# Kernel tuning notes

Hardware: AMD Instinct MI355X
Metric: run time of the kernel (lower is better)

The kernel has to match this reference:

```python
"""Two-layer hybrid decoder trunk with parallel head-group token mixing.

Each layer runs a macaron SwiGLU FFN pair around one parallel token-mixing sub-layer:
  x = x + 1/2 * SwiGLU_1(RMSNorm(x))
  h = RMSNorm(x); p = h @ W_in   (one combined projection, columns split among head groups)
    group A (8 ch-groups, 512 ch): Conformer conv module: GLU -> causal depthwise conv(31) -> LayerNorm -> swish
    group B (8 heads, 512 ch):     chunked causal spatial gating: u * (tril(W_s) v_chunk + b), chunks of 128
    group C (16 q heads / 4 kv heads, 1024 ch): sliding-window(128) GQA with per-head sinks, partial rotary
  x = x + concat(A, B, C) @ W_out
  x = x + 1/2 * SwiGLU_2(RMSNorm(x))
Final RMSNorm.

Inputs: x (BATCH, SEQ, D_MODEL) float32, positions (BATCH, SEQ) int32, per-layer weights stacked on a
leading DEPTH axis. Output: (BATCH, SEQ, D_MODEL).
"""
import jax, jax.numpy as jnp
from jax import lax

D_MODEL = 2048
BATCH = 4
SEQ = 4096
DEPTH = 2

D_MIX = D_MODEL
HEAD_DIM = 64
N_Q_HEADS = 16
N_KV_HEADS = 4
GQ = N_Q_HEADS // N_KV_HEADS
WINDOW = 128
ATTN_BLOCK = 128
ROT_DIM = HEAD_DIM // 4
ROPE_THETA = 500000.0
CONV_GROUPS = 8
CONV_CH = CONV_GROUPS * HEAD_DIM
CONV_WIDTH = 31
SGU_HEADS = 8
SGU_CH = SGU_HEADS * HEAD_DIM
SGU_CHUNK = 128
D_FF = 5632
FFN_RESIDUAL_WEIGHT = 0.5
NORM_EPS = 1e-5

Q_END = N_Q_HEADS * HEAD_DIM
K_END = Q_END + N_KV_HEADS * HEAD_DIM
V_END = K_END + N_KV_HEADS * HEAD_DIM
CONV_END = V_END + 2 * CONV_CH
IN_COLS = CONV_END + 2 * SGU_CH


def rms_norm(x, g):
    xf = x.astype(jnp.float32)
    y = xf * lax.rsqrt(jnp.mean(xf * xf, axis=-1, keepdims=True) + NORM_EPS)
    return (y * g.astype(jnp.float32)).astype(x.dtype)


def layer_norm(x, g, b):
    xf = x.astype(jnp.float32)
    mu = jnp.mean(xf, axis=-1, keepdims=True)
    xc = xf - mu
    y = xc * lax.rsqrt(jnp.mean(xc * xc, axis=-1, keepdims=True) + NORM_EPS)
    return (y * g.astype(jnp.float32) + b.astype(jnp.float32)).astype(x.dtype)


def swiglu(h, w_in, w_out):
    gu = h @ w_in
    return (jax.nn.silu(gu[..., :D_FF]) * gu[..., D_FF:]) @ w_out


def rope_tables(positions):
    inv_freq = 1.0 / (ROPE_THETA ** (jnp.arange(0, ROT_DIM, 2, dtype=jnp.float32) / ROT_DIM))
    ang = positions.astype(jnp.float32)[..., None] * inv_freq
    return jnp.cos(ang), jnp.sin(ang)


def apply_partial_rope(t, cos, sin):
    half = ROT_DIM // 2
    t1 = t[..., :half].astype(jnp.float32)
    t2 = t[..., half:ROT_DIM].astype(jnp.float32)
    c = cos[:, :, None, :]
    s = sin[:, :, None, :]
    rot = jnp.concatenate([t1 * c - t2 * s, t2 * c + t1 * s], axis=-1).astype(t.dtype)
    return jnp.concatenate([rot, t[..., ROT_DIM:]], axis=-1)


def sliding_window_attention(q, k, v, sinks):
    B, S = q.shape[0], q.shape[1]
    nb = S // ATTN_BLOCK
    qb = q.reshape(B, nb, ATTN_BLOCK, N_KV_HEADS, GQ, HEAD_DIM)

    def with_prev(t):
        tb = t.reshape(B, nb, ATTN_BLOCK, N_KV_HEADS, HEAD_DIM)
        prev = jnp.concatenate([jnp.zeros_like(tb[:, :1]), tb[:, :-1]], axis=1)
        return jnp.concatenate([prev, tb], axis=2)

    kk, vv = with_prev(k), with_prev(v)
    scores = jnp.einsum('bnqhgd,bnkhd->bnhgqk', qb, kk).astype(jnp.float32) * (HEAD_DIM ** -0.5)
    qi = jnp.arange(ATTN_BLOCK)[:, None]
    kj = jnp.arange(2 * ATTN_BLOCK)[None, :]
    dist = qi + ATTN_BLOCK - kj
    band = (dist >= 0) & (dist < WINDOW)
    kpos = jnp.arange(nb)[:, None, None] * ATTN_BLOCK + kj[None] - ATTN_BLOCK
    mask = band[None] & (kpos >= 0)
    scores = jnp.where(mask[None, :, None, None], scores, jnp.float32(-1e30))
    s = sinks.astype(jnp.float32).reshape(N_KV_HEADS, GQ)[None, None, :, :, None, None]
    m = jnp.maximum(jnp.max(scores, axis=-1, keepdims=True), s)
    p = jnp.exp(scores - m)
    p = p / (jnp.sum(p, axis=-1, keepdims=True) + jnp.exp(s - m))
    out = jnp.einsum('bnhgqk,bnkhd->bnqhgd', p.astype(v.dtype), vv)
    return out.reshape(B, S, N_Q_HEADS * HEAD_DIM)


def conv_module(a, dw_w, dw_b, ln_g, ln_b):
    h = a[..., :CONV_CH] * jax.nn.sigmoid(a[..., CONV_CH:])
    hp = jnp.pad(h, ((0, 0), (CONV_WIDTH - 1, 0), (0, 0)))
    y = lax.conv_general_dilated(hp, dw_w[:, None, :].astype(h.dtype), window_strides=(1,),
                                 padding='VALID', dimension_numbers=('NWC', 'WIO', 'NWC'),
                                 feature_group_count=CONV_CH) + dw_b
    return jax.nn.silu(layer_norm(y, ln_g, ln_b))


def spatial_gating(a, ln_g, ln_b, w_s, b_s):
    B, S = a.shape[0], a.shape[1]
    u = a[..., :SGU_CH]
    v = layer_norm(a[..., SGU_CH:], ln_g, ln_b)
    vb = v.reshape(B, S // SGU_CHUNK, SGU_CHUNK, SGU_HEADS, HEAD_DIM)
    causal = jnp.tril(jnp.ones((SGU_CHUNK, SGU_CHUNK), dtype=bool))
    ws = jnp.where(causal[None], w_s, jnp.zeros_like(w_s))
    mixed = jnp.einsum('hts,bnshd->bnthd', ws, vb) + b_s.T[None, None, :, :, None]
    return u * mixed.reshape(B, S, SGU_CH)


def setup_inputs(seed: int = 0) -> dict:
    key = jax.random.key(seed)
    ks = jax.random.split(key, 24)
    L, D, F = DEPTH, D_MODEL, D_FF
    nrm = lambda k, shape, scale: jax.random.normal(k, shape, jnp.float32) * scale
    gain = lambda k, shape: 1.0 + 0.05 * jax.random.normal(k, shape, jnp.float32)
    x = jax.random.normal(ks[0], (BATCH, SEQ, D), jnp.float32)
    offs = jax.random.randint(ks[1], (BATCH, 1), 0, 1024, dtype=jnp.int32)
    positions = (jnp.arange(SEQ, dtype=jnp.int32)[None, :] + offs).astype(jnp.int32)
    return {
        'x': x,
        'positions': positions,
        'norm_ffn1': gain(ks[2], (L, D)),
        'ffn1_w_in': nrm(ks[3], (L, D, 2 * F), D ** -0.5),
        'ffn1_w_out': nrm(ks[4], (L, F, D), F ** -0.5),
        'norm_mix': gain(ks[5], (L, D)),
        'w_in': nrm(ks[6], (L, D, IN_COLS), D ** -0.5),
        'conv_dw_w': nrm(ks[7], (L, CONV_WIDTH, CONV_CH), CONV_WIDTH ** -0.5),
        'conv_dw_b': nrm(ks[8], (L, CONV_CH), 0.02),
        'conv_ln_g': gain(ks[9], (L, CONV_CH)),
        'conv_ln_b': nrm(ks[10], (L, CONV_CH), 0.02),
        'sgu_ln_g': gain(ks[11], (L, SGU_CH)),
        'sgu_ln_b': nrm(ks[12], (L, SGU_CH), 0.02),
        'sgu_w': nrm(ks[13], (L, SGU_HEADS, SGU_CHUNK, SGU_CHUNK), SGU_CHUNK ** -0.5),
        'sgu_b': 1.0 + 0.1 * jax.random.normal(ks[14], (L, SGU_HEADS, SGU_CHUNK), jnp.float32),
        'attn_sinks': nrm(ks[15], (L, N_Q_HEADS), 0.5),
        'w_out': nrm(ks[16], (L, D_MIX, D), D_MIX ** -0.5),
        'norm_ffn2': gain(ks[17], (L, D)),
        'ffn2_w_in': nrm(ks[18], (L, D, 2 * F), D ** -0.5),
        'ffn2_w_out': nrm(ks[19], (L, F, D), F ** -0.5),
        'final_norm': gain(ks[20], (D,)),
    }


def reference(x, positions, norm_ffn1, ffn1_w_in, ffn1_w_out, norm_mix, w_in, conv_dw_w, conv_dw_b,
              conv_ln_g, conv_ln_b, sgu_ln_g, sgu_ln_b, sgu_w, sgu_b, attn_sinks, w_out,
              norm_ffn2, ffn2_w_in, ffn2_w_out, final_norm):
    B, S = x.shape[0], x.shape[1]
    cos, sin = rope_tables(positions)
    for l in range(DEPTH):
        h = rms_norm(x, norm_ffn1[l])
        x = x + FFN_RESIDUAL_WEIGHT * swiglu(h, ffn1_w_in[l], ffn1_w_out[l])
        h = rms_norm(x, norm_mix[l])
        p = h @ w_in[l]
        q = apply_partial_rope(p[..., :Q_END].reshape(B, S, N_Q_HEADS, HEAD_DIM), cos, sin)
        k = apply_partial_rope(p[..., Q_END:K_END].reshape(B, S, N_KV_HEADS, HEAD_DIM), cos, sin)
        v = p[..., K_END:V_END].reshape(B, S, N_KV_HEADS, HEAD_DIM)
        attn = sliding_window_attention(q, k, v, attn_sinks[l])
        conv = conv_module(p[..., V_END:CONV_END], conv_dw_w[l], conv_dw_b[l],
                           conv_ln_g[l], conv_ln_b[l])
        sgu = spatial_gating(p[..., CONV_END:], sgu_ln_g[l], sgu_ln_b[l],
                             sgu_w[l], sgu_b[l])
        x = x + jnp.concatenate([attn, conv, sgu], axis=-1) @ w_out[l]
        h = rms_norm(x, norm_ffn2[l])
        x = x + FFN_RESIDUAL_WEIGHT * swiglu(h, ffn2_w_in[l], ffn2_w_out[l])
    return rms_norm(x, final_norm)
```

## Files before the change

kernel.hip:

```cpp
#include <hip/hip_runtime.h>
#include <hip/hip_cooperative_groups.h>
#include <cstdio>
#include <cstdint>
namespace cg = cooperative_groups;
namespace pg8 {
#define PG8_LAS __attribute__((address_space(3)))
typedef unsigned short bf16_t;
typedef short bf16x8 __attribute__((ext_vector_type(8)));
typedef float f32x4 __attribute__((ext_vector_type(4)));
typedef unsigned u32x4 __attribute__((ext_vector_type(4)));
constexpr int BM = 256, BK = 64, HALF = 128, HTB = HALF * BK * 2  , STAGE_BYTES = 8 * HTB, NXCD = 8, WGM = 8;

__host__ __device__ __forceinline__ int lds_byte(int r, int c) { const int st = (r >> 4) * 2 + (c >> 5), rr = r & 15, cc = c & 31, ob = rr * 64 + cc * 2; return st * 1024 + (ob ^ (((ob >> 9) & 1) << 5)); }
__host__ __device__ __forceinline__ void stage_rc(int b, int& R, int& C) { const int st = b / 1024, sb = b % 1024, swz = sb ^ (((sb >> 9) & 1) << 5); R = (st >> 1) * 16 + swz / 64; C = (st & 1) * 32 + (swz % 64) / 2; }
__host__ __device__ __forceinline__ int perm32(int rho) { const int n = rho >> 4, i = rho & 15; return 8 * (i >> 2) + 4 * n + (i & 3); }

struct Unit { int pm, pn; };
struct Gemm { const bf16_t* A; const bf16_t* Bt; int M, N, K; };

struct StaticOrder {
    int nM, nN, nwg, G, c;
    __host__ __device__ void init(int M, int N, int G_, int c_) { nM = M / BM; nN = N / BM; nwg = nM * nN; G = G_; c = c_; }
    __host__ __device__ bool next(int i, Unit& u) const {
        const long L = (long)i * G + c; if (L >= nwg) return false;
        int wgid = (int)L; { const int q = nwg / NXCD, r = nwg % NXCD, xcd = wgid % NXCD, off = wgid / NXCD; wgid = (xcd < r ? xcd * (q + 1) : r * (q + 1) + (xcd - r) * q) + off; }
        const int nig = WGM * nN, gid = wgid / nig, fm = gid * WGM, gsz = (nM - fm) < WGM ? (nM - fm) : WGM;
        u.pm = fm + ((wgid % nig) % gsz); u.pn = (wgid % nig) / gsz; return true;
    }
    __device__ __forceinline__ void a_ready(const Unit&) const {}
    __device__ __forceinline__ void done(const Unit&) const {}
};

__device__ __forceinline__ unsigned cvt_pk_bf16(float lo, float hi) { unsigned r; asm volatile("v_cvt_pk_bf16_f32 %0, %1, %2" : "=v"(r) : "v"(lo), "v"(hi)); return r; }
typedef float f32x2 __attribute__((ext_vector_type(2)));
template <class Epi, class Sched, bool ALIGN_EPI = false, bool SP2 = false>
__device__ __forceinline__ void gemm_phase(PG8_LAS unsigned char* lds, const Gemm g, const Sched& S, const Epi& E) {
    int tid_ = threadIdx.x; asm volatile("" : "+v"(tid_));
    const int tid = tid_, wid = __builtin_amdgcn_readfirstlane(tid >> 6), lane = tid & 63, wr = wid >> 2, wc = wid & 3, fr = lane & 15, fq = lane >> 4;
    const int K = g.K, nt = K / BK;
    unsigned voffA[2], voffB[2];
#pragma unroll
    for (int i = 0; i < 2; ++i) { int R, C; stage_rc(tid * 16 + i * 8192, R, C); const int Rb = Epi::PERM ? ((R & ~31) + perm32(R & 31)) : R;
        voffA[i] = (unsigned)(R * K + C) * 2u; voffB[i] = (unsigned)(Rb * K + C) * 2u; }
    const size_t kstep = (size_t)(BK * 2);
    const size_t hstep = (size_t)HALF * K * 2;
    const size_t tstep = 2 * hstep;
    const unsigned ldsw = (unsigned)wid * 1024u;
    const int aoff = lds_byte(wr * 64 + fr, fq * 8), boff = lds_byte(wc * 32 + fr, fq * 8);
#define PG8_SA(b, h) (((b) * 2 + (h)) * HTB)
#define PG8_SB(b, h) ((4 + (b) * 2 + (h)) * HTB)
#define PG8_STAGE(bufoff, gbase, voff) do { _Pragma("unroll") for (int _i = 0; _i < 2; ++_i) \
        __builtin_amdgcn_global_load_lds((const unsigned*)((const char*)(gbase) + (voff)[_i]), (PG8_LAS unsigned*)(lds + (bufoff) + ldsw + _i * 8192), 16, 0, 0); } while (0)
#define PG8_LDA(dst, b, h) do { _Pragma("unroll") for (int m = 0; m < 4; ++m) _Pragma("unroll") for (int k = 0; k < 2; ++k) dst[m][k] = *(const PG8_LAS bf16x8*)(lds + PG8_SA(b, h) + aoff + m * 2048 + k * 1024); } while (0)
#define PG8_LDB(dst, b, h) do { _Pragma("unroll") for (int n = 0; n < 2; ++n) _Pragma("unroll") for (int k = 0; k < 2; ++k) dst[n][k] = *(const PG8_LAS bf16x8*)(lds + PG8_SB(b, h) + boff + n * 2048 + k * 1024); } while (0)
#define PG8_MMA(ai, bj, At, Bt) do { __builtin_amdgcn_s_setprio(1); _Pragma("unroll") for (int m = 0; m < 4; ++m) _Pragma("unroll") for (int n = 0; n < 2; ++n) _Pragma("unroll") for (int k = 0; k < 2; ++k) \
        acc[ai][bj][m][n] = __builtin_amdgcn_mfma_f32_16x16x32_bf16(Bt[n][k], At[m][k], acc[ai][bj][m][n], 0, 0, 0); __builtin_amdgcn_s_setprio(0); } while (0)
#define PG8_WAIT_V(n) asm volatile("s_waitcnt vmcnt(" #n ")" ::: "memory")
#define PG8_WAIT_L(n) asm volatile("s_waitcnt lgkmcnt(" #n ")" ::: "memory")
#define PG8_BAR __builtin_amdgcn_s_barrier()
#define PG8_SCHED __builtin_amdgcn_sched_barrier(0)
    Unit cur, nxt; int ui = 0;
    if (!S.next(0, cur)) return;
    f32x4 acc[2][2][4][2];
#pragma unroll
    for (int a = 0; a < 2; ++a)
#pragma unroll
        for (int b = 0; b < 2; ++b)
#pragma unroll
            for (int m = 0; m < 4; ++m)
#pragma unroll
                for (int n = 0; n < 2; ++n) acc[a][b][m][n] = (f32x4){0.f, 0.f, 0.f, 0.f};
    bf16x8 At[4][2], B0[2][2], B1[2][2];
    const char* cA = (const char*)g.A + (size_t)cur.pm * tstep; const char* cB = (const char*)g.Bt + (size_t)cur.pn * tstep;
    S.a_ready(cur);
    if constexpr (SP2) {
        PG8_STAGE(PG8_SB(0, 0), cB, voffB); PG8_STAGE(PG8_SB(0, 1), cB + hstep, voffB); PG8_STAGE(PG8_SA(0, 0), cA, voffA); PG8_STAGE(PG8_SA(0, 1), cA + hstep, voffA);
        if (wr == 1) PG8_BAR;
        PG8_WAIT_V(2); PG8_BAR;
        PG8_STAGE(PG8_SB(1, 0), cB + kstep, voffB); PG8_STAGE(PG8_SA(1, 0), cA + kstep, voffA); PG8_STAGE(PG8_SB(1, 1), cB + hstep + kstep, voffB);
        PG8_WAIT_V(6); PG8_BAR;
    } else {
        PG8_STAGE(PG8_SB(0, 0), cB, voffB); PG8_STAGE(PG8_SA(0, 0), cA, voffA); PG8_STAGE(PG8_SB(0, 1), cB + hstep, voffB); PG8_STAGE(PG8_SA(0, 1), cA + hstep, voffA);
        if (wr == 1) PG8_BAR;
        PG8_WAIT_V(4); PG8_BAR;
        PG8_STAGE(PG8_SB(1, 0), cB + kstep, voffB); PG8_STAGE(PG8_SA(1, 0), cA + kstep, voffA); PG8_STAGE(PG8_SB(1, 1), cB + hstep + kstep, voffB);
        PG8_WAIT_V(6); PG8_BAR;
    }
    for (;;) {
        const bool has_next = S.next(ui + 1, nxt);
        const char* nA = has_next ? (const char*)g.A + (size_t)nxt.pm * tstep : cA; const char* nB = has_next ? (const char*)g.Bt + (size_t)nxt.pn * tstep : cB;
        for (int t = 0; t < nt; t += 2) {
            const bool last = (t == nt - 2);
            const char* a1 = cA + (size_t)(t + 1) * kstep;
            const char* a2 = last ? nA : cA + (size_t)(t + 2) * kstep; const char* b2 = last ? nB : cB + (size_t)(t + 2) * kstep;
            const char* a3 = a2 + kstep; const char* b3 = b2 + kstep;
            if (last && has_next) S.a_ready(nxt);
            if constexpr (SP2) {
            PG8_LDB(B0, 0, 0); PG8_LDB(B1, 0, 1); PG8_SCHED; PG8_LDA(At, 0, 0); PG8_STAGE(PG8_SA(1, 1), a1 + hstep, voffA);
            PG8_WAIT_V(8); PG8_WAIT_L(0); PG8_BAR; PG8_MMA(0, 0, At, B0); PG8_MMA(0, 1, At, B1); PG8_BAR; PG8_SCHED;
            PG8_LDA(At, 0, 1); PG8_STAGE(PG8_SB(0, 0), b2, voffB); PG8_STAGE(PG8_SB(0, 1), b2 + hstep, voffB); PG8_STAGE(PG8_SA(0, 0), a2, voffA);
            PG8_WAIT_V(8); PG8_WAIT_L(0); PG8_BAR; PG8_MMA(1, 0, At, B0); PG8_MMA(1, 1, At, B1); PG8_BAR; PG8_SCHED;
            PG8_LDB(B0, 1, 0); PG8_LDB(B1, 1, 1); PG8_SCHED; PG8_LDA(At, 1, 0); PG8_STAGE(PG8_SA(0, 1), a2 + hstep, voffA);
            PG8_WAIT_V(8); PG8_WAIT_L(0); PG8_BAR; PG8_MMA(0, 0, At, B0); PG8_MMA(0, 1, At, B1); PG8_BAR; PG8_SCHED;
            PG8_LDA(At, 1, 1); PG8_STAGE(PG8_SB(1, 0), b3, voffB); PG8_STAGE(PG8_SB(1, 1), b3 + hstep, voffB); PG8_STAGE(PG8_SA(1, 0), a3, voffA);
            PG8_WAIT_V(8); PG8_WAIT_L(0); PG8_BAR; PG8_MMA(1, 0, At, B0); PG8_MMA(1, 1, At, B1); PG8_BAR; PG8_SCHED;
            } else {
            PG8_LDB(B0, 0, 0); PG8_SCHED; PG8_LDA(At, 0, 0); PG8_STAGE(PG8_SA(1, 1), a1 + hstep, voffA);
            PG8_WAIT_L(8); PG8_BAR; PG8_WAIT_L(0); PG8_MMA(0, 0, At, B0); PG8_BAR; PG8_SCHED;
            PG8_LDB(B1, 0, 1); PG8_STAGE(PG8_SB(0, 0), b2, voffB);
            PG8_BAR; PG8_WAIT_L(0); PG8_MMA(0, 1, At, B1); PG8_BAR;
            PG8_LDA(At, 0, 1); PG8_STAGE(PG8_SA(0, 0), a2, voffA);
            PG8_BAR; PG8_WAIT_L(0); PG8_MMA(1, 0, At, B0); PG8_BAR; PG8_SCHED;
            PG8_STAGE(PG8_SB(0, 1), b2 + hstep, voffB);
            PG8_WAIT_V(6); PG8_BAR; PG8_MMA(1, 1, At, B1); PG8_BAR;
            PG8_LDB(B0, 1, 0); PG8_SCHED; PG8_LDA(At, 1, 0); PG8_STAGE(PG8_SA(0, 1), a2 + hstep, voffA);
            PG8_WAIT_L(8); PG8_BAR; PG8_WAIT_L(0); PG8_MMA(0, 0, At, B0); PG8_BAR; PG8_SCHED;
            PG8_LDB(B1, 1, 1); PG8_STAGE(PG8_SB(1, 0), b3, voffB);
            PG8_BAR; PG8_WAIT_L(0); PG8_MMA(0, 1, At, B1); PG8_BAR;
            PG8_LDA(At, 1, 1); PG8_STAGE(PG8_SA(1, 0), a3, voffA);
            PG8_BAR; PG8_WAIT_L(0); PG8_MMA(1, 0, At, B0); PG8_BAR; PG8_SCHED;
            PG8_STAGE(PG8_SB(1, 1), b3 + hstep, voffB);
            PG8_WAIT_V(6); PG8_BAR; PG8_MMA(1, 1, At, B1); PG8_BAR;
            }
        }
        if constexpr (ALIGN_EPI) { if (wr == 0) PG8_BAR; }
        if constexpr (!Epi::AFTER_DRAIN) { E(acc, cur, wr, wc, fr, fq); S.done(cur); }
        if (!has_next) break;
#pragma unroll
        for (int a = 0; a < 2; ++a)
#pragma unroll
            for (int b = 0; b < 2; ++b)
#pragma unroll
                for (int m = 0; m < 4; ++m)
#pragma unroll
                    for (int n = 0; n < 2; ++n) acc[a][b][m][n] = (f32x4){0.f, 0.f, 0.f, 0.f};
        cur = nxt; cA = nA; cB = nB; ++ui;
        if constexpr (ALIGN_EPI) { if (wr == 1) PG8_BAR; }
    }
    PG8_WAIT_V(0);
    if constexpr (!ALIGN_EPI) { if (wr == 0) PG8_BAR; }
    PG8_BAR;
    if constexpr (Epi::AFTER_DRAIN) { E.fused(acc, cur, wr, wc, fr, fq, lds, wid, lane); S.done(cur); }
#undef PG8_SA
#undef PG8_SB
#undef PG8_STAGE
#undef PG8_LDA
#undef PG8_LDB
#undef PG8_MMA
#undef PG8_WAIT_V
#undef PG8_WAIT_L
#undef PG8_BAR
#undef PG8_SCHED
}
}

#define LAS __attribute__((address_space(3)))
typedef unsigned short bf16;
typedef unsigned v4u __attribute__((ext_vector_type(4)));
typedef unsigned v2u __attribute__((ext_vector_type(2)));
typedef float f32x4 __attribute__((ext_vector_type(4)));
typedef short bf16x8 __attribute__((ext_vector_type(8)));
typedef LAS unsigned char* ldsp;

constexpr int M = 16384, D = 2048, FF = 5632, NFF = 2 * FF, NIN = 3584, PW = 3072, SEQ = 4096;
constexpr float EPS = 1e-5f, LOG2E = 1.4426950408889634f;
constexpr int NTHREADS = 512, NWAVES = 8;
constexpr int LDS_BYTES = 147456;

constexpr size_t MiB = 1u << 20;
constexpr size_t WS_SS = 1 * MiB;
constexpr size_t WS_CS = 2 * MiB;
constexpr size_t WS_W = 4 * MiB;
constexpr size_t WL_F1I = 0, WL_F1O = 44 * MiB, WL_IN = 66 * MiB, WL_OUT = 80 * MiB, WL_F2I = 88 * MiB, WL_F2O = 132 * MiB, WL_SIZE = 154 * MiB;
constexpr size_t WS_XB = WS_W + 2 * WL_SIZE;
constexpr size_t WS_ACT = WS_XB + 64 * MiB;
constexpr size_t WS_P = WS_ACT, WS_MX = WS_ACT + 96 * MiB;
constexpr size_t WS_END = WS_ACT + 176 * MiB;

__device__ __forceinline__ float bflo(unsigned u) { return __uint_as_float(u << 16); }
__device__ __forceinline__ float bfhi(unsigned u) { return __uint_as_float(u & 0xffff0000u); }
__device__ __forceinline__ unsigned pk(float lo, float hi) { return pg8::cvt_pk_bf16(lo, hi); }
__device__ __forceinline__ float wave_sum(float v) {
#pragma unroll
    for (int o = 1; o < 64; o <<= 1) v += __shfl_xor(v, o);
    return v;
}
__device__ __forceinline__ float fast_sigmoid(float x) { return __builtin_amdgcn_rcpf(1.0f + __builtin_amdgcn_exp2f(-x * LOG2E)); }

struct EpiSwiGLU {
    static constexpr bool PERM = true, AFTER_DRAIN = false;
    bf16* O; const float* ss;
    __device__ __forceinline__ void operator()(const f32x4 (&acc)[2][2][4][2], const pg8::Unit& u, int wr, int wc, int fr, int fq) const {
        const int row0 = u.pm * 256 + wr * 64 + fr, col0 = u.pn * 128 + wc * 32 + 8 * fq;
#pragma unroll
        for (int ai = 0; ai < 2; ++ai)
#pragma unroll
            for (int m = 0; m < 4; ++m) {
                const int row = row0 + ai * 128 + m * 16;
                const float r = rsqrtf(ss[row] * (1.0f / D) + EPS);
                float o[8];
#pragma unroll
                for (int n = 0; n < 2; ++n)
#pragma unroll
                    for (int i = 0; i < 4; ++i) { const float g = acc[ai][0][m][n][i] * r, uu = acc[ai][1][m][n][i] * r; o[4 * n + i] = g * fast_sigmoid(g) * uu; }
                v4u w; w.x = pk(o[0], o[1]); w.y = pk(o[2], o[3]); w.z = pk(o[4], o[5]); w.w = pk(o[6], o[7]);
                *(v4u*)(O + (size_t)row * FF + col0) = w;
                if (m & 1) asm volatile("" ::: "memory");
            }
    }
};
struct EpiResid {
    static constexpr bool PERM = true, AFTER_DRAIN = false;
    const float* base; float* out; bf16* xb; float* ss_out; float scale;
    __device__ __forceinline__ void operator()(const f32x4 (&acc)[2][2][4][2], const pg8::Unit& u, int wr, int wc, int fr, int fq) const {
        const int row0 = u.pm * 256 + wr * 64 + fr, col0 = u.pn * 256 + wc * 32 + 8 * fq;
#pragma unroll
        for (int ai = 0; ai < 2; ++ai)
#pragma unroll
            for (int m = 0; m < 4; ++m) {
                const int row = row0 + ai * 128 + m * 16; float sq = 0.f;
#pragma unroll
                for (int bj = 0; bj < 2; ++bj) {
                    const size_t off = (size_t)row * D + col0 + bj * 128;
                    const f32x4 b0 = *(const f32x4*)(base + off), b1 = *(const f32x4*)(base + off + 4);
                    const f32x4 x0 = b0 + acc[ai][bj][m][0] * scale, x1 = b1 + acc[ai][bj][m][1] * scale;
                    *(f32x4*)(out + off) = x0; *(f32x4*)(out + off + 4) = x1;
                    v4u w; w.x = pk(x0[0], x0[1]); w.y = pk(x0[2], x0[3]); w.z = pk(x1[0], x1[1]); w.w = pk(x1[2], x1[3]);
                    *(v4u*)(xb + off) = w;
                    sq += (x0[0] * x0[0] + x0[1] * x0[1]) + (x0[2] * x0[2] + x0[3] * x0[3]) + (x1[0] * x1[0] + x1[1] * x1[1]) + (x1[2] * x1[2] + x1[3] * x1[3]);
                }
                sq += __shfl_xor(sq, 16); sq += __shfl_xor(sq, 32);
                if (fq == 0) unsafeAtomicAdd(ss_out + row, sq);
                asm volatile("" ::: "memory");
            }
    }
};
struct EpiMixIn {
    static constexpr bool PERM = true, AFTER_DRAIN = false;
    bf16* P; const float* ss; const float* cs;
    __device__ __forceinline__ void operator()(const f32x4 (&acc)[2][2][4][2], const pg8::Unit& u, int wr, int wc, int fr, int fq) const {
        const int row0 = u.pm * 256 + wr * 64 + fr, pn = u.pn, lc = wc * 32 + 8 * fq;
#pragma unroll
        for (int ai = 0; ai < 2; ++ai)
#pragma unroll
            for (int m = 0; m < 4; ++m) {
                const int row = row0 + ai * 128 + m * 16;
                const float r = rsqrtf(ss[row] * (1.0f / D) + EPS);
                f32x4 a0 = acc[ai][0][m][0] * r, a1 = acc[ai][0][m][1] * r, b0 = acc[ai][1][m][0] * r, b1 = acc[ai][1][m][1] * r;
                bf16* prow = P + (size_t)row * PW;
                if (pn >= 6 && pn < 10) {
                    float o[8];
#pragma unroll
                    for (int i = 0; i < 4; ++i) { o[i] = a0[i] * fast_sigmoid(b0[i]); o[4 + i] = a1[i] * fast_sigmoid(b1[i]); }
                    v4u w; w.x = pk(o[0], o[1]); w.y = pk(o[2], o[3]); w.z = pk(o[4], o[5]); w.w = pk(o[6], o[7]);
                    *(v4u*)(prow + 1536 + 128 * (pn - 6) + lc) = w;
                } else {
                    if (pn < 5) {
                        if ((wc & 1) == 0) {
                            f32x4 pa0, pa1, pb0, pb1;
#pragma unroll
                            for (int i = 0; i < 4; ++i) { pa0[i] = __shfl_xor(a0[i], 16); pa1[i] = __shfl_xor(a1[i], 16); pb0[i] = __shfl_xor(b0[i], 16); pb1[i] = __shfl_xor(b1[i], 16); }
                            if (fq < 2) {
                                const float* c = cs + (size_t)row * 16;
                                const f32x4 c0 = *(const f32x4*)c, c1 = *(const f32x4*)(c + 4); f32x4 s0 = *(const f32x4*)(c + 8), s1 = *(const f32x4*)(c + 12);
                                if (fq == 0) { s0 = -s0; s1 = -s1; }
                                a0 = a0 * c0 + pa0 * s0; a1 = a1 * c1 + pa1 * s1; b0 = b0 * c0 + pb0 * s0; b1 = b1 * c1 + pb1 * s1;
                            }
                        }
                        if (pn < 4) { a0 = a0 * 0.125f; a1 = a1 * 0.125f; b0 = b0 * 0.125f; b1 = b1 * 0.125f; }
                    }
                    const int cb = (pn <= 5 ? 256 * pn : 256 * pn - 512) + lc;
                    v4u w; w.x = pk(a0[0], a0[1]); w.y = pk(a0[2], a0[3]); w.z = pk(a1[0], a1[1]); w.w = pk(a1[2], a1[3]);
                    *(v4u*)(prow + cb) = w;
                    v4u z; z.x = pk(b0[0], b0[1]); z.y = pk(b0[2], b0[3]); z.z = pk(b1[0], b1[1]); z.w = pk(b1[2], b1[3]);
                    *(v4u*)(prow + cb + 128) = z;
                }
                asm volatile("" ::: "memory");
            }
    }
};

__device__ __forceinline__ void transpose_item(const float* W, int K, int N, const float* g, bf16* WT, int k0, int n0, int sn0, LAS float* scr, int lane) {
#pragma unroll 8
    for (int i = 0; i < 32; ++i) { const int kk = 2 * i + (lane >> 5); float w = W[(size_t)(k0 + kk) * N + sn0 + (lane & 31)]; if (g) w *= g[k0 + kk]; scr[kk * 33 + (lane & 31)] = w; }
    asm volatile("s_waitcnt lgkmcnt(0)" ::: "memory");
    const int c = lane & 7;
#pragma unroll
    for (int j = 0; j < 4; ++j) { const int n = (lane >> 3) + 8 * j; const LAS float* s = scr + (8 * c) * 33 + n;
        v4u o; o.x = pk(s[0 * 33], s[1 * 33]); o.y = pk(s[2 * 33], s[3 * 33]); o.z = pk(s[4 * 33], s[5 * 33]); o.w = pk(s[6 * 33], s[7 * 33]);
        *(v4u*)(WT + (size_t)(n0 + n) * K + k0 + 8 * c) = o; }
    asm volatile("s_waitcnt lgkmcnt(0)" ::: "memory");
}
__device__ __forceinline__ int src_col(int mode, int n0) {
    if (mode == 1) return ((n0 >> 7) & 1) * FF + 128 * (n0 >> 8) + (n0 & 127);
    if (mode == 2) { const int pn = n0 >> 8; if (pn >= 6 && pn < 10) return 1536 + 512 * ((n0 >> 7) & 1) + 128 * (pn - 6) + (n0 & 127); }
    return n0;
}
__device__ __forceinline__ void convert_matrix(const float* W, int K, int N, const float* g, bf16* WT, int mode, int item, LAS float* scr, int lane) {
    const int nblk = N / 32, kb = item / nblk, nb = item % nblk;
    transpose_item(W, K, N, g, WT, 64 * kb, 32 * nb, src_col(mode, 32 * nb), scr, lane);
}

struct Args {
    const float* x; const int* pos;
    const float *norm_ffn1, *ffn1_w_in, *ffn1_w_out, *norm_mix, *w_in, *conv_dw_w, *conv_dw_b, *conv_ln_g, *conv_ln_b, *sgu_ln_g, *sgu_ln_b, *sgu_w, *sgu_b, *attn_sinks, *w_out,
        *norm_ffn2, *ffn2_w_in, *ffn2_w_out, *final_norm;
    float* out; unsigned char* ws;
};

__device__ __forceinline__ void prologue(const Args& a, ldsp lds, int gw, int NGW, int lane, int wave) {
    LAS float* scr = (LAS float*)(lds + wave * 16384);
    constexpr int I_FI = (D / 64) * (NFF / 32), I_FO = (FF / 64) * (D / 32), I_IN = (D / 64) * (NIN / 32), I_OUT = (D / 64) * (D / 32);
    constexpr int I_LAYER = 2 * I_FI + 2 * I_FO + I_IN + I_OUT;
    for (int it = gw; it < 2 * I_LAYER; it += NGW) {
        const int l = it / I_LAYER; int r = it % I_LAYER;
        unsigned char* wl = a.ws + WS_W + (size_t)l * WL_SIZE;
        if (r < I_FI) { convert_matrix(a.ffn1_w_in + (size_t)l * D * NFF, D, NFF, a.norm_ffn1 + l * D, (bf16*)(wl + WL_F1I), 1, r, scr, lane); continue; } r -= I_FI;
        if (r < I_FI) { convert_matrix(a.ffn2_w_in + (size_t)l * D * NFF, D, NFF, a.norm_ffn2 + l * D, (bf16*)(wl + WL_F2I), 1, r, scr, lane); continue; } r -= I_FI;
        if (r < I_IN) { convert_matrix(a.w_in + (size_t)l * D * NIN, D, NIN, a.norm_mix + l * D, (bf16*)(wl + WL_IN), 2, r, scr, lane); continue; } r -= I_IN;
        if (r < I_FO) { convert_matrix(a.ffn1_w_out + (size_t)l * FF * D, FF, D, nullptr, (bf16*)(wl + WL_F1O), 0, r, scr, lane); continue; } r -= I_FO;
        if (r < I_FO) { convert_matrix(a.ffn2_w_out + (size_t)l * FF * D, FF, D, nullptr, (bf16*)(wl + WL_F2O), 0, r, scr, lane); continue; } r -= I_FO;
        convert_matrix(a.w_out + (size_t)l * D * D, D, D, nullptr, (bf16*)(wl + WL_OUT), 0, r, scr, lane);
    }
}

__device__ __forceinline__ void prologue_rows(const Args& a, int gw, int NGW, int lane, int gtid, int NGT) {
    bf16* XB = (bf16*)(a.ws + WS_XB); float* ss0 = (float*)(a.ws + WS_SS);
    for (int m = gw; m < M; m += NGW) {
        const f32x4* xr = (const f32x4*)(a.x + (size_t)m * D) + lane; v2u* o8 = (v2u*)(XB + (size_t)m * D) + lane; float s = 0.f;
#pragma unroll
        for (int j = 0; j < 8; ++j) { const f32x4 v = xr[64 * j]; s += (v[0] * v[0] + v[1] * v[1]) + (v[2] * v[2] + v[3] * v[3]); v2u w; w.x = pk(v[0], v[1]); w.y = pk(v[2], v[3]); o8[64 * j] = w; }
        s = wave_sum(s);
        if (lane == 0) ss0[m] = s;
    }
    for (int i = gtid; i < 6 * M; i += NGT) ss0[M + i] = 0.f;
    float* cs = (float*)(a.ws + WS_CS);
    for (int i = gtid; i < M * 8; i += NGT) {
        const int m = i >> 3, f = i & 7;
        const float invf[8] = {1.0f, 0.193922758102417f, 0.03760603070259094f, 0.00729266507551074f, 0.001414213445968926f, 0.00027424818836152554f, 5.318296462064609e-05f, 1.0313385246263351e-05f};
        float fr_ = invf[0];
#pragma unroll
        for (int k = 1; k < 8; ++k) fr_ = (f == k) ? invf[k] : fr_;
        const float ang = (float)a.pos[m] * fr_;
        double t = (double)ang * 0.15915494309189533577; t -= __builtin_rint(t);
        const float tf = (float)t;
        cs[(size_t)m * 16 + f] = __builtin_amdgcn_cosf(tf); cs[(size_t)m * 16 + 8 + f] = __builtin_amdgcn_sinf(tf);
    }
}

#define MFMA16(a, b, c) __builtin_amdgcn_mfma_f32_16x16x32_bf16(a, b, c, 0, 0, 0)

__device__ __forceinline__ void attn_unit(ldsp lds, const bf16* P, bf16* MX, const float* sinks, int b, int n, int g, int tid) {
    const int lane = tid & 63, wid = tid >> 6, fr = lane & 15, fq = lane >> 4;
    ldsp Kl = lds; ldsp Vl = lds + 36864;
    const int tok0 = b * SEQ + n * 128;
#pragma unroll
    for (int i = 0; i < 4; ++i) {
        const int p = tid + 512 * i, key = p >> 3, ch = p & 7;
        v4u kv = {0u, 0u, 0u, 0u}, vv = {0u, 0u, 0u, 0u};
        if (n > 0 || key >= 128) { const bf16* src = P + (size_t)(tok0 - 128 + key) * PW + 64 * g + 8 * ch; kv = *(const v4u*)(src + 1024); vv = *(const v4u*)(src + 1280); }
        *(LAS v4u*)(Kl + key * 144 + ch * 16) = kv;
#pragma unroll
        for (int j = 0; j < 8; ++j) { const unsigned e = (vv[j >> 1] >> (16 * (j & 1))) & 0xffffu; *(LAS unsigned short*)(Vl + (8 * ch + j) * 528 + key * 2) = (unsigned short)e; }
    }
    __syncthreads();
    const int hq = 4 * g + (wid >> 1), half = wid & 1;
    const float sink = sinks[hq];
    for (int mt = 0; mt < 4; ++mt) {
        const int mp = 4 * half + mt;
        const bf16* qrow = P + (size_t)(tok0 + 16 * mp + fr) * PW + 64 * hq + 8 * fq;
        const bf16x8 q0 = *(const bf16x8*)qrow, q1 = *(const bf16x8*)(qrow + 32);
        f32x4 s[9];
#pragma unroll
        for (int kt = 0; kt < 9; ++kt) {
            ldsp kp = Kl + (16 * (mp + kt) + fr) * 144 + fq * 16;
            const bf16x8 k0 = *(const LAS bf16x8*)kp, k1 = *(const LAS bf16x8*)(kp + 64);
            f32x4 z = {0.f, 0.f, 0.f, 0.f};
            z = MFMA16(k0, q0, z); z = MFMA16(k1, q1, z); s[kt] = z;
        }
#pragma unroll
        for (int i = 0; i < 4; ++i) { if (!(4 * fq + i > fr)) s[0][i] = -1e30f; if (!(4 * fq + i <= fr)) s[8][i] = -1e30f; }
        if (n == 0) {
#pragma unroll
            for (int kt = 0; kt < 8; ++kt) if (mp + kt < 8) s[kt] = (f32x4){-1e30f, -1e30f, -1e30f, -1e30f};
        }
        float mx = sink;
#pragma unroll
        for (int kt = 0; kt < 9; ++kt) mx = fmaxf(mx, fmaxf(fmaxf(s[kt][0], s[kt][1]), fmaxf(s[kt][2], s[kt][3])));
        mx = fmaxf(mx, __shfl_xor(mx, 16)); mx = fmaxf(mx, __shfl_xor(mx, 32));
        float sum = 0.f;
#pragma unroll
        for (int kt = 0; kt < 9; ++kt)
#pragma unroll
            for (int i = 0; i < 4; ++i) { const float p = __builtin_amdgcn_exp2f((s[kt][i] - mx) * LOG2E); s[kt][i] = p; sum += p; }
        sum += __shfl_xor(sum, 16); sum += __shfl_xor(sum, 32);
        sum += __builtin_amdgcn_exp2f((sink - mx) * LOG2E);
        const float inv = 1.0f / sum;
        f32x4 o[4];
#pragma unroll
        for (int nd = 0; nd < 4; ++nd) o[nd] = (f32x4){0.f, 0.f, 0.f, 0.f};
#pragma unroll
        for (int sp = 0; sp < 5; ++sp) {
            const int tA = mp + 2 * sp, tB = (sp < 4) ? tA + 1 : tA;
            v4u pw; pw.x = pk(s[2 * sp][0], s[2 * sp][1]); pw.y = pk(s[2 * sp][2], s[2 * sp][3]);
            const int iB = (sp < 4) ? 2 * sp + 1 : 8;
            if (sp < 4) { pw.z = pk(s[iB][0], s[iB][1]); pw.w = pk(s[iB][2], s[iB][3]); } else { pw.z = 0u; pw.w = 0u; }
            const bf16x8 pf = __builtin_bit_cast(bf16x8, pw);
#pragma unroll
            for (int nd = 0; nd < 4; ++nd) {
                ldsp vr = Vl + (16 * nd + fr) * 528 + 8 * fq;
                v4u vw; const v2u va = *(const LAS v2u*)(vr + 32 * tA), vb = *(const LAS v2u*)(vr + 32 * tB);
                vw.x = va.x; vw.y = va.y; vw.z = vb.x; vw.w = vb.y;
                o[nd] = MFMA16(__builtin_bit_cast(bf16x8, vw), pf, o[nd]);
            }
        }
        bf16* orow = MX + (size_t)(tok0 + 16 * mp + fr) * D + 64 * hq + 4 * fq;
#pragma unroll
        for (int nd = 0; nd < 4; ++nd) { v2u w; w.x = pk(o[nd][0] * inv, o[nd][1] * inv); w.y = pk(o[nd][2] * inv, o[nd][3] * inv); *(v2u*)(orow + 16 * nd) = w; }
    }
    __syncthreads();
}

__device__ __forceinline__ void conv_unit(ldsp lds, const bf16* P, bf16* MX, const float* dw_w, const float* dw_b, const float* ln_g, const float* ln_b, int cu, int tid) {
    const int lane = tid & 63, wid = tid >> 6;
    const int tok0 = 64 * cu, s0 = tok0 & (SEQ - 1);
    for (int p = tid; p < 94 * 64; p += NTHREADS) {
        const int r = p >> 6, c = p & 63; v4u v = {0u, 0u, 0u, 0u};
        if (s0 - 30 + r >= 0) v = *(const v4u*)(P + (size_t)(tok0 - 30 + r) * PW + 1536 + 8 * c);
        *(LAS v4u*)(lds + r * 1040 + c * 16) = v;
    }
    __syncthreads();
    const int c0 = 8 * lane;
    float acc[8][8];
#pragma unroll
    for (int t = 0; t < 8; ++t)
#pragma unroll
        for (int c = 0; c < 8; ++c) acc[t][c] = 0.f;
#pragma unroll 1
    for (int j = 0; j < 31; ++j) {
        const f32x4 w0 = *(const f32x4*)(dw_w + j * 512 + c0), w1 = *(const f32x4*)(dw_w + j * 512 + c0 + 4);
#pragma unroll
        for (int t = 0; t < 8; ++t) {
            const v4u hv = *(const LAS v4u*)(lds + (8 * wid + t + j) * 1040 + lane * 16);
            acc[t][0] += bflo(hv.x) * w0[0]; acc[t][1] += bfhi(hv.x) * w0[1]; acc[t][2] += bflo(hv.y) * w0[2]; acc[t][3] += bfhi(hv.y) * w0[3];
            acc[t][4] += bflo(hv.z) * w1[0]; acc[t][5] += bfhi(hv.z) * w1[1]; acc[t][6] += bflo(hv.w) * w1[2]; acc[t][7] += bfhi(hv.w) * w1[3];
        }
    }
    const f32x4 bb0 = *(const f32x4*)(dw_b + c0), bb1 = *(const f32x4*)(dw_b + c0 + 4), g0 = *(const f32x4*)(ln_g + c0), g1 = *(const f32x4*)(ln_g + c0 + 4), e0 = *(const f32x4*)(ln_b + c0), e1 = *(const f32x4*)(ln_b + c0 + 4);
#pragma unroll
    for (int t = 0; t < 8; ++t) {
        float y[8]; float s = 0.f;
#pragma unroll
        for (int c = 0; c < 8; ++c) { y[c] = acc[t][c] + (c < 4 ? bb0[c & 3] : bb1[c & 3]); s += y[c]; }
        const float mean = wave_sum(s) * (1.0f / 512.0f); float q = 0.f;
#pragma unroll
        for (int c = 0; c < 8; ++c) { y[c] -= mean; q += y[c] * y[c]; }
        const float rstd = rsqrtf(wave_sum(q) * (1.0f / 512.0f) + EPS);
#pragma unroll
        for (int c = 0; c < 8; ++c) { const float yn = y[c] * rstd * (c < 4 ? g0[c & 3] : g1[c & 3]) + (c < 4 ? e0[c & 3] : e1[c & 3]); y[c] = yn * fast_sigmoid(yn); }
        v4u w; w.x = pk(y[0], y[1]); w.y = pk(y[2], y[3]); w.z = pk(y[4], y[5]); w.w = pk(y[6], y[7]);
        *(v4u*)(MX + (size_t)(tok0 + 8 * wid + t) * D + 1024 + c0) = w;
    }
    __syncthreads();
}

__device__ __forceinline__ void sgu_unit(ldsp lds, const bf16* P, bf16* MX, const float* ln_g, const float* ln_b, const float* w_s, const float* b_s, int ck, int hf, int tid) {
    const int lane = tid & 63, wid = tid >> 6, fr = lane & 15, fq = lane >> 4;
    const int tok0 = 128 * ck, c0 = 8 * lane;
    {
        const f32x4 g0 = *(const f32x4*)(ln_g + c0), g1 = *(const f32x4*)(ln_g + c0 + 4), e0 = *(const f32x4*)(ln_b + c0), e1 = *(const f32x4*)(ln_b + c0 + 4);
#pragma unroll 2
        for (int i = 0; i < 16; ++i) {
            const int sidx = 16 * wid + i;
            const v4u raw = *(const v4u*)(P + (size_t)(tok0 + sidx) * PW + 2560 + c0);
            float v[8] = {bflo(raw.x), bfhi(raw.x), bflo(raw.y), bfhi(raw.y), bflo(raw.z), bfhi(raw.z), bflo(raw.w), bfhi(raw.w)};
            float s = 0.f;
#pragma unroll
            for (int c = 0; c < 8; ++c) s += v[c];
            const float mean = wave_sum(s) * (1.0f / 512.0f); float q = 0.f;
#pragma unroll
            for (int c = 0; c < 8; ++c) { v[c] -= mean; q += v[c] * v[c]; }
            const float rstd = rsqrtf(wave_sum(q) * (1.0f / 512.0f) + EPS);
            if ((lane >> 5) == hf) {
#pragma unroll
                for (int c = 0; c < 8; ++c) { const float vn = v[c] * rstd * (c < 4 ? g0[c & 3] : g1[c & 3]) + (c < 4 ? e0[c & 3] : e1[c & 3]);
                    *(LAS unsigned short*)(lds + ((c0 & 255) + c) * 272 + 2 * sidx) = (unsigned short)(pk(vn, 0.f) & 0xffffu); }
            }
        }
    }
    __syncthreads();
    const int hl = wid >> 1, hh = 4 * hf + hl, th = wid & 1;
    for (int m = 0; m < 4; ++m) {
        const int t0 = 64 * th + 16 * m, t = t0 + fr;
        f32x4 acc[4];
#pragma unroll
        for (int nd = 0; nd < 4; ++nd) acc[nd] = (f32x4){0.f, 0.f, 0.f, 0.f};
        const float* wrow = w_s + ((size_t)hh * 128 + t) * 128;
        const int nks = (t0 + 15) / 32 + 1;
        for (int ks = 0; ks < nks; ++ks) {
            const int sb = 32 * ks + 8 * fq;
            f32x4 wa = *(const f32x4*)(wrow + sb), wb = *(const f32x4*)(wrow + sb + 4);
#pragma unroll
            for (int i = 0; i < 4; ++i) { wa[i] = (sb + i <= t) ? wa[i] : 0.f; wb[i] = (sb + 4 + i <= t) ? wb[i] : 0.f; }
            v4u ww; ww.x = pk(wa[0], wa[1]); ww.y = pk(wa[2], wa[3]); ww.z = pk(wb[0], wb[1]); ww.w = pk(wb[2], wb[3]);
            const bf16x8 wf = __builtin_bit_cast(bf16x8, ww);
#pragma unroll
            for (int nd = 0; nd < 4; ++nd) {
                const bf16x8 vf = *(const LAS bf16x8*)(lds + (64 * hl + 16 * nd + fr) * 272 + 64 * ks + 16 * fq);
                acc[nd] = MFMA16(vf, wf, acc[nd]);
            }
        }
        const float bias = b_s[hh * 128 + t];
#pragma unroll
        for (int nd = 0; nd < 4; ++nd) {
            const int ch = 64 * hh + 16 * nd + 4 * fq;
            const v2u uu = *(const v2u*)(P + (size_t)(tok0 + t) * PW + 2048 + ch);
            v2u w; w.x = pk((acc[nd][0] + bias) * bflo(uu.x), (acc[nd][1] + bias) * bfhi(uu.x)); w.y = pk((acc[nd][2] + bias) * bflo(uu.y), (acc[nd][3] + bias) * bfhi(uu.y));
            *(v2u*)(MX + (size_t)(tok0 + t) * D + 1536 + ch) = w;
        }
    }
    __syncthreads();
}

typedef const __attribute__((address_space(4))) Args* kargp;
__device__ __forceinline__ kargp kargs() { kargp p = (kargp)__builtin_amdgcn_kernarg_segment_ptr(); asm volatile("" : "+s"(p)); return p; }
__global__ void __launch_bounds__(NTHREADS, 2) fwd_megakernel(Args a_unused) {
    extern __shared__ __attribute__((aligned(16))) unsigned char lds_raw[];
    cg::grid_group grid = cg::this_grid();
    ldsp lds = (ldsp)lds_raw;
    const int tid = threadIdx.x, lane = tid & 63, wave = __builtin_amdgcn_readfirstlane(tid >> 6);
    const int G = gridDim.x, bid = blockIdx.x;
    const int gw = bid * NWAVES + wave, NGW = G * NWAVES, gtid = bid * NTHREADS + tid, NGT = G * NTHREADS;
    unsigned char* ws = kargs()->ws;

    prologue(a_unused, lds, gw, NGW, lane, wave); prologue_rows(a_unused, gw, NGW, lane, gtid, NGT);
    grid.sync();

    for (int step = 0; step < 6; ++step) {
        const int l = step / 3, sub = step % 3;
        ws = kargs()->ws; const unsigned char* wl = ws + WS_W + (size_t)l * WL_SIZE;
        float* ssb = (float*)(ws + WS_SS); const float* cs = (const float*)(ws + WS_CS);
        bf16* XB = (bf16*)(ws + WS_XB); bf16* ACT = (bf16*)(ws + WS_ACT); bf16* PB = (bf16*)(ws + WS_P); bf16* MX = (bf16*)(ws + WS_MX);
        const float* ss_in = ssb + (size_t)step * M; float* ss_out = ssb + (size_t)(step + 1) * M;
        const bf16* A2; const bf16* B2; int K2; float scale;
        if (sub != 1) {
            pg8::Gemm g{XB, (const bf16*)(wl + (sub == 0 ? WL_F1I : WL_F2I)), M, NFF, D}; pg8::StaticOrder S; S.init(M, NFF, G, bid);
            EpiSwiGLU E{ACT, ss_in};
            pg8::gemm_phase<EpiSwiGLU, pg8::StaticOrder, true, true>(lds, g, S, E);
            grid.sync();
            A2 = ACT; B2 = (const bf16*)(wl + (sub == 0 ? WL_F1O : WL_F2O)); K2 = FF; scale = 0.5f;
        } else {
            {
                pg8::Gemm g{XB, (const bf16*)(wl + WL_IN), M, NIN, D}; pg8::StaticOrder S; S.init(M, NIN, G, bid);
                EpiMixIn E{PB, ss_in, cs};
                pg8::gemm_phase<EpiMixIn, pg8::StaticOrder, true, true>(lds, g, S, E);
            }
            grid.sync();
            for (int u = bid; u < 1024; u += G) {
                kargp a = kargs(); int tl = threadIdx.x; asm volatile("" : "+v"(tl));
                if (u < 512) attn_unit(lds, PB, MX, a->attn_sinks + l * 16, u >> 7, (u & 127) >> 2, u & 3, tl);
                else if (u < 768) conv_unit(lds, PB, MX, a->conv_dw_w + (size_t)l * 31 * 512, a->conv_dw_b + l * 512, a->conv_ln_g + l * 512, a->conv_ln_b + l * 512, u - 512, tl);
                else sgu_unit(lds, PB, MX, a->sgu_ln_g + l * 512, a->sgu_ln_b + l * 512, a->sgu_w + (size_t)l * 8 * 128 * 128, a->sgu_b + l * 8 * 128, (u - 768) >> 1, (u - 768) & 1, tl);
            }
            grid.sync();
            A2 = MX; B2 = (const bf16*)(wl + WL_OUT); K2 = D; scale = 1.0f;
        }
        {
            pg8::Gemm g{A2, B2, M, D, K2}; pg8::StaticOrder S; S.init(M, D, G, bid);
            kargp a = kargs(); float* outp = a->out;
            EpiResid E{step == 0 ? a->x : (const float*)outp, outp, XB, ss_out, scale};
            pg8::gemm_phase<EpiResid, pg8::StaticOrder, true, true>(lds, g, S, E);
        }
        grid.sync();
    }
    {
        kargp a = kargs(); const float* ss = (const float*)(a->ws + WS_SS) + (size_t)6 * M; float* outp = a->out; const float* fng = a->final_norm;
        for (int m = gw; m < M; m += NGW) {
            const float r = rsqrtf(ss[m] * (1.0f / D) + EPS);
            f32x4* xr = (f32x4*)(outp + (size_t)m * D) + lane; const f32x4* gr = (const f32x4*)fng + lane;
#pragma unroll
            for (int j = 0; j < 8; ++j) { const f32x4 v = xr[64 * j], gg = gr[64 * j]; xr[64 * j] = v * r * gg; }
        }
    }
}

extern "C" void kernel_launch(void* const* d_in, const int* in_sizes, int n_in, void* d_out, int out_size, void* d_ws, size_t ws_size, hipStream_t stream) {
    static int grid_blocks = 0;
    if (grid_blocks == 0) {
        if (n_in != 21 || out_size != M * D || ws_size < WS_END) { fprintf(stderr, "kernel_launch: unexpected shapes (n_in %d out %d ws %zu need %zu)\n", n_in, out_size, ws_size, (size_t)WS_END); grid_blocks = -1; return; }
        int dev = 0, cus = 0, per_cu = 0;
        (void)hipGetDevice(&dev);
        (void)hipDeviceGetAttribute(&cus, hipDeviceAttributeMultiprocessorCount, dev);
        if (hipFuncSetAttribute((const void*)fwd_megakernel, hipFuncAttributeMaxDynamicSharedMemorySize, LDS_BYTES) != hipSuccess) { fprintf(stderr, "kernel_launch: hipFuncSetAttribute failed\n"); grid_blocks = -1; return; }
        if (hipOccupancyMaxActiveBlocksPerMultiprocessor(&per_cu, (const void*)fwd_megakernel, NTHREADS, LDS_BYTES) != hipSuccess || per_cu < 1) { fprintf(stderr, "kernel_launch: occupancy query says %d\n", per_cu); per_cu = 1; (void)hipGetLastError(); }
        grid_blocks = cus * per_cu;
    }
    if (grid_blocks < 0) return;
    Args a{};
    a.x = (const float*)d_in[0]; a.pos = (const int*)d_in[1];
    a.norm_ffn1 = (const float*)d_in[2]; a.ffn1_w_in = (const float*)d_in[3]; a.ffn1_w_out = (const float*)d_in[4]; a.norm_mix = (const float*)d_in[5]; a.w_in = (const float*)d_in[6];
    a.conv_dw_w = (const float*)d_in[7]; a.conv_dw_b = (const float*)d_in[8]; a.conv_ln_g = (const float*)d_in[9]; a.conv_ln_b = (const float*)d_in[10];
    a.sgu_ln_g = (const float*)d_in[11]; a.sgu_ln_b = (const float*)d_in[12]; a.sgu_w = (const float*)d_in[13]; a.sgu_b = (const float*)d_in[14]; a.attn_sinks = (const float*)d_in[15];
    a.w_out = (const float*)d_in[16]; a.norm_ffn2 = (const float*)d_in[17]; a.ffn2_w_in = (const float*)d_in[18]; a.ffn2_w_out = (const float*)d_in[19]; a.final_norm = (const float*)d_in[20];
    a.out = (float*)d_out; a.ws = (unsigned char*)d_ws;
    void* args[] = {&a};
    hipError_t e = hipLaunchCooperativeKernel((const void*)fwd_megakernel, dim3(grid_blocks), dim3(NTHREADS), args, LDS_BYTES, stream);
    if (e != hipSuccess) fprintf(stderr, "kernel_launch: cooperative launch failed: %s (grid %d)\n", hipGetErrorString(e), grid_blocks);
}
```

Before: 5.772 ms.

## Replace cooperative grid syncs with hierarchical per-XCD atomic barrier

Replaces the grid.sync calls between megakernel phases with a two-level barrier. Blocks first count up on a per-XCD counter, and one leader per XCD then meets the other leaders on a top-level counter. This is meant to cut cross-die atomic traffic and barrier latency. It adds spin timeouts, probe repeat macros that default to 1, and full unrolling of the transpose load loop. The risks are correctness of the generation counting, and the barrier words living at the start of the workspace, where they could overlap other workspace regions.

```diff
diff --git a/kernel.hip b/kernel.hip
--- a/kernel.hip
+++ b/kernel.hip
@@ -281,7 +281,7 @@
 };
 
 __device__ __forceinline__ void transpose_item(const float* W, int K, int N, const float* g, bf16* WT, int k0, int n0, int sn0, LAS float* scr, int lane) {
-#pragma unroll 8
+#pragma unroll
     for (int i = 0; i < 32; ++i) { const int kk = 2 * i + (lane >> 5); float w = W[(size_t)(k0 + kk) * N + sn0 + (lane & 31)]; if (g) w *= g[k0 + kk]; scr[kk * 33 + (lane & 31)] = w; }
     asm volatile("s_waitcnt lgkmcnt(0)" ::: "memory");
     const int c = lane & 7;
@@ -522,6 +522,74 @@
     __syncthreads();
 }
 
+#define XB_TMO      128
+#define XB_XCNT(j)  (256  + 64 * (j))
+#define XB_XSUB(j)  (1280 + 64 * (j))
+#define XB_XGEN(j)  (2304 + 64 * (j))
+#define XB_TOP      3328
+#define XB_TOPGEN   3392
+#define XCD_BAR_WORDS 3456
+#define XB_SPIN_CAP (1u << 23)
+
+__device__ __forceinline__ unsigned xb_ld(unsigned* p)              { return __hip_atomic_load(p, __ATOMIC_RELAXED, __HIP_MEMORY_SCOPE_AGENT); }
+__device__ __forceinline__ unsigned xb_add(unsigned* p, unsigned v) { return __hip_atomic_fetch_add(p, v, __ATOMIC_RELAXED, __HIP_MEMORY_SCOPE_AGENT); }
+__device__ __forceinline__ unsigned xb_xcc_id() { return (unsigned)__builtin_amdgcn_s_getreg((3 << 11) | 20) & 0xFu; }
+#define XB_SPIN(cond, bar) do { unsigned _sp = 0; while (cond) { __builtin_amdgcn_s_sleep(1); \
+    if ((++_sp & 255u) == 0u) { if (xb_ld(&(bar)[XB_TMO])) break; if (_sp > XB_SPIN_CAP) { atomicAdd(&(bar)[XB_TMO], 1u); break; } } } } while (0)
+
+struct XcdBarrier {
+    unsigned* bar; unsigned x;
+    volatile LAS unsigned* st;
+};
+
+__device__ __forceinline__ XcdBarrier xcd_barrier_post(unsigned* bar, volatile LAS unsigned* st) {
+    XcdBarrier b; b.bar = bar; b.x = xb_xcc_id(); b.st = st;
+    if (threadIdx.x == 0) (void)xb_add(&bar[XB_XCNT(b.x)], 1u);
+    return b;
+}
+__device__ __forceinline__ void xcd_barrier_complete(unsigned* bar, unsigned x, unsigned& nloc, unsigned& nx) {
+    const unsigned G = gridDim.x * gridDim.y * gridDim.z;
+    unsigned sum, cnt, mine, sp = 0u;
+    for (;;) {
+        sum = 0u; cnt = 0u; mine = 0u;
+#pragma unroll
+        for (unsigned j = 0; j < 16; ++j) { const unsigned c = xb_ld(&bar[XB_XCNT(j)]); sum += c; cnt += (c > 0u) ? 1u : 0u; mine = (j == x) ? c : mine; }
+        if (sum == G) break;
+        __builtin_amdgcn_s_sleep(1);
+        if ((++sp & 255u) == 0u) { if (xb_ld(&bar[XB_TMO])) break; if (sp > XB_SPIN_CAP) { atomicAdd(&bar[XB_TMO], 1u); break; } }
+    }
+    nloc = mine > 0u ? mine : 1u; nx = cnt > 0u ? cnt : 1u;
+}
+
+__device__ __forceinline__ void xcd_barrier(const XcdBarrier& b) {
+    asm volatile("s_waitcnt vmcnt(0)" ::: "memory");
+    __syncthreads();
+    if (threadIdx.x == 0) {
+        unsigned* bar = b.bar;
+        __builtin_amdgcn_s_waitcnt(0);
+        unsigned nloc = b.st[0], nx = b.st[1];
+        if (nloc == 0u) { xcd_barrier_complete(bar, b.x, nloc, nx); b.st[0] = nloc; b.st[1] = nx; }
+        const unsigned old = xb_add(&bar[XB_XSUB(b.x)], 1u);
+        const unsigned gen = old / nloc;
+        if (old + 1u == (gen + 1u) * nloc) {
+            __builtin_amdgcn_fence(__ATOMIC_RELEASE, "agent");
+            asm volatile("s_waitcnt vmcnt(0)" ::: "memory");
+            const unsigned og = xb_add(&bar[XB_TOP], 1u);
+            const unsigned tg = og / nx;
+            if (og + 1u == (tg + 1u) * nx) xb_add(&bar[XB_TOPGEN], 1u);
+            else XB_SPIN(xb_ld(&bar[XB_TOPGEN]) == tg, bar);
+            __builtin_amdgcn_fence(__ATOMIC_ACQUIRE, "agent");
+            xb_add(&bar[XB_XGEN(b.x)], 1u);
+            asm volatile("s_waitcnt vmcnt(0)" ::: "memory");
+        } else {
+            XB_SPIN(xb_ld(&bar[XB_XGEN(b.x)]) == gen, bar);
+            __builtin_amdgcn_fence(__ATOMIC_ACQUIRE, "agent");
+            asm volatile("s_waitcnt vmcnt(0)" ::: "memory");
+        }
+    }
+    __syncthreads();
+}
+
 typedef const __attribute__((address_space(4))) Args* kargp;
 __device__ __forceinline__ kargp kargs() { kargp p = (kargp)__builtin_amdgcn_kernarg_segment_ptr(); asm volatile("" : "+s"(p)); return p; }
 __global__ void __launch_bounds__(NTHREADS, 2) fwd_megakernel(Args a_unused) {
@@ -533,8 +601,22 @@
     const int gw = bid * NWAVES + wave, NGW = G * NWAVES, gtid = bid * NTHREADS + tid, NGT = G * NTHREADS;
     unsigned char* ws = kargs()->ws;
 
-    prologue(a_unused, lds, gw, NGW, lane, wave); prologue_rows(a_unused, gw, NGW, lane, gtid, NGT);
+#ifndef PROBE_PRO
+#define PROBE_PRO 1
+#endif
+#ifndef PROBE_MIX
+#define PROBE_MIX 1
+#endif
+#ifndef PROBE_FFI
+#define PROBE_FFI 1
+#endif
+    volatile LAS unsigned* bar_st = (volatile LAS unsigned*)(lds + LDS_BYTES - 64);
+    if (tid < 2) bar_st[tid] = 0u;
+    if (bid == 0) { unsigned* bw = (unsigned*)a_unused.ws; for (int i = tid; i < XCD_BAR_WORDS; i += NTHREADS) bw[i] = 0u; }
+    for (int rep = 0; rep < PROBE_PRO; ++rep) prologue(a_unused, lds, gw, NGW, lane, wave);
+    prologue_rows(a_unused, gw, NGW, lane, gtid, NGT);
     grid.sync();
+    const XcdBarrier xbar = xcd_barrier_post((unsigned*)ws, bar_st);
 
     for (int step = 0; step < 6; ++step) {
         const int l = step / 3, sub = step % 3;
@@ -546,8 +628,8 @@
         if (sub != 1) {
             pg8::Gemm g{XB, (const bf16*)(wl + (sub == 0 ? WL_F1I : WL_F2I)), M, NFF, D}; pg8::StaticOrder S; S.init(M, NFF, G, bid);
             EpiSwiGLU E{ACT, ss_in};
-            pg8::gemm_phase<EpiSwiGLU, pg8::StaticOrder, true, true>(lds, g, S, E);
-            grid.sync();
+            for (int rep = 0; rep < PROBE_FFI; ++rep) pg8::gemm_phase<EpiSwiGLU, pg8::StaticOrder, true, true>(lds, g, S, E);
+            xcd_barrier(xbar);
             A2 = ACT; B2 = (const bf16*)(wl + (sub == 0 ? WL_F1O : WL_F2O)); K2 = FF; scale = 0.5f;
         } else {
             {
@@ -555,14 +637,15 @@
                 EpiMixIn E{PB, ss_in, cs};
                 pg8::gemm_phase<EpiMixIn, pg8::StaticOrder, true, true>(lds, g, S, E);
             }
-            grid.sync();
+            xcd_barrier(xbar);
+            for (int rep = 0; rep < PROBE_MIX; ++rep)
             for (int u = bid; u < 1024; u += G) {
                 kargp a = kargs(); int tl = threadIdx.x; asm volatile("" : "+v"(tl));
                 if (u < 512) attn_unit(lds, PB, MX, a->attn_sinks + l * 16, u >> 7, (u & 127) >> 2, u & 3, tl);
                 else if (u < 768) conv_unit(lds, PB, MX, a->conv_dw_w + (size_t)l * 31 * 512, a->conv_dw_b + l * 512, a->conv_ln_g + l * 512, a->conv_ln_b + l * 512, u - 512, tl);
                 else sgu_unit(lds, PB, MX, a->sgu_ln_g + l * 512, a->sgu_ln_b + l * 512, a->sgu_w + (size_t)l * 8 * 128 * 128, a->sgu_b + l * 8 * 128, (u - 768) >> 1, (u - 768) & 1, tl);
             }
-            grid.sync();
+            xcd_barrier(xbar);
             A2 = MX; B2 = (const bf16*)(wl + WL_OUT); K2 = D; scale = 1.0f;
         }
         {
@@ -571,7 +654,7 @@
             EpiResid E{step == 0 ? a->x : (const float*)outp, outp, XB, ss_out, scale};
             pg8::gemm_phase<EpiResid, pg8::StaticOrder, true, true>(lds, g, S, E);
         }
-        grid.sync();
+        xcd_barrier(xbar);
     }
     {
         kargp a = kargs(); const float* ss = (const float*)(a->ws + WS_SS) + (size_t)6 * M; float* outp = a->out; const float* fng = a->final_norm;
```

Measured after the change: 5.573 ms. -3.5%, faster.
